# Performance work log

Hardware: AMD Instinct MI355X
Metric: run time of the kernel (lower is better)

## Reference

```python
"""One inference step (1 layer) of a hybrid decoder: parallel head groups of an HGRN2 gated linear recurrence and a chunked gMLP-style spatial-gating mixer, followed by a SwiGLU FFN. Sandwich RMSNorm and adaLN shift/scale/gate from a per-sequence conditioning vector wrap both sub-layers.

Inputs:
  x_prompt (BATCH, SEQ, D_MODEL), x_sample (DEC_BATCH, DEC_SEQ, D_MODEL)
  state_hgrn (DEPTH, DEC_BATCH, H_A, DK_A, DV_A): HGRN2 recurrent state after PAST_LEN tokens
  c_prompt (BATCH, D_MODEL), c_sample (DEC_BATCH, D_MODEL): conditioning vectors
  then the weights (leading DEPTH axis; lb_logits has DEPTH+1 rows).
Returns the tuple:
  y_prompt (BATCH, SEQ, D_MODEL)
  y_sample (DEC_BATCH, DEC_SEQ, D_MODEL)
  state_hgrn_prompt (DEPTH, BATCH, H_A, DK_A, DV_A)      final recurrent state of prompts
  state_hgrn_sample (DEPTH, DEC_BATCH, H_A, DK_A, DV_A)  updated recurrent state of samples
  state_cmlp_v_prompt (DEPTH, BATCH, R_p, H_B, DH_B)    normalised v rows of the chunk holding the last prompt token (R_p = 128 here)
  state_cmlp_v_sample (DEPTH, DEC_BATCH, DEC_SEQ, H_B, DH_B) normalised v rows of the new chunk started at PAST_LEN
"""
import jax, jax.numpy as jnp
from jax import lax

D_MODEL = 1024
BATCH = 8
SEQ = 2048
DEPTH = 1
DEC_BATCH = 128
DEC_SEQ = 8

D_MIX = D_MODEL
D_A = D_MIX // 2
D_B = D_MIX - D_A
H_A = 4
DK_A = D_A // H_A
DV_A = D_A // H_A
H_B = 4
DH_B = D_B // H_B
CMLP_CHUNK = 128
GLA_CHUNK = 64
D_FF = -(-8 * D_MODEL // (3 * 256)) * 256
N_IN = 4 * D_A + 2 * D_B
EPS = 1e-6


def rmsnorm(x, g):
    xf = x.astype(jnp.float32)
    y = xf * lax.rsqrt(jnp.mean(xf * xf, axis=-1, keepdims=True) + EPS)
    return (y * g.astype(jnp.float32)).astype(x.dtype)


def layernorm(x, g, b):
    xf = x.astype(jnp.float32)
    mu = jnp.mean(xf, axis=-1, keepdims=True)
    xc = xf - mu
    y = xc * lax.rsqrt(jnp.mean(xc * xc, axis=-1, keepdims=True) + EPS)
    return (y * g.astype(jnp.float32) + b.astype(jnp.float32)).astype(x.dtype)


def hgrn2_recurrence(q, logf, k, v, s0):
    """Per-token causal S_t = diag(f_t) S_{t-1} + k_t v_t^T, o_t = S_t^T q_t, evaluated blockwise.
    q, logf, k: (B, L, H, K); v: (B, L, H, V); s0: (B, H, K, V) float32."""
    B, L = q.shape[0], q.shape[1]
    C = GLA_CHUNK
    N = -(-L // C)
    pad = N * C - L
    padw = ((0, 0), (0, pad), (0, 0), (0, 0))
    q, logf, k, v = [jnp.pad(a.astype(jnp.float32), padw).reshape((B, N, C) + a.shape[2:])
                     for a in (q, logf, k, v)]
    b = jnp.cumsum(logf, axis=2)
    b_last = b[:, :, -1:]
    qd = q * jnp.exp(b)
    kd = k * jnp.exp(-b)
    causal = jnp.tril(jnp.ones((C, C), dtype=bool))
    scores = jnp.einsum('bnthk,bnshk->bnhts', qd, kd)
    scores = jnp.where(causal, scores, 0.0)
    o_intra = jnp.einsum('bnhts,bnshv->bnthv', scores, v)
    k_end = k * jnp.exp(b_last - b)
    ds = jnp.einsum('bnshk,bnshv->bnhkv', k_end, v)
    decay = jnp.exp(b_last[:, :, 0])

    def step(s, inp):
        d, dsn = inp
        return d[..., None] * s + dsn, s

    s_final, s_start = lax.scan(step, s0, (jnp.moveaxis(decay, 1, 0), jnp.moveaxis(ds, 1, 0)))
    s_start = jnp.moveaxis(s_start, 0, 1)
    o_inter = jnp.einsum('bnthk,bnhkv->bnthv', qd, s_start)
    o = (o_intra + o_inter).reshape(B, N * C, q.shape[3], v.shape[4])[:, :L]
    return o, s_final


def hgrn2_mixer(zq, zf, zi, zg, lb, gnorm_w, s0):
    B, L, _ = zq.shape
    q = zq.reshape(B, L, H_A, DK_A)
    lbh = lb.reshape(H_A, DK_A)
    f = lbh + (1.0 - lbh) * jax.nn.sigmoid(zf.reshape(B, L, H_A, DK_A).astype(jnp.float32))
    logf = jnp.log(f)
    k = 1.0 - f
    v = zi.reshape(B, L, H_A, DV_A)
    o, s_new = hgrn2_recurrence(q, logf, k, v, s0.astype(jnp.float32))
    o = rmsnorm(o, gnorm_w) * jax.nn.silu(zg.reshape(B, L, H_A, DV_A).astype(jnp.float32))
    return o.reshape(B, L, D_A).astype(zq.dtype), s_new


def chunk_mlp_mixer(zu, zv, ln_g, ln_b, w_s, b_s):
    """gMLP spatial gating within 128-position chunks, causal (lower-triangular W_s per group)."""
    B, L, _ = zu.shape
    C = CMLP_CHUNK
    u = jax.nn.gelu(zu).reshape(B, L, H_B, DH_B)
    v = layernorm(jax.nn.gelu(zv), ln_g, ln_b).reshape(B, L, H_B, DH_B)
    N = -(-L // C)
    pad = N * C - L
    vp = jnp.pad(v, ((0, 0), (0, pad), (0, 0), (0, 0))).reshape(B, N, C, H_B, DH_B)
    ws = jnp.where(jnp.tril(jnp.ones((C, C), dtype=bool)), w_s, 0.0)
    mixed = jnp.einsum('hts,bnshd->bnthd', ws, vp) + jnp.transpose(b_s)[None, None, :, :, None]
    mixed = mixed.reshape(B, N * C, H_B, DH_B)[:, :L]
    out = (u * mixed).reshape(B, L, D_B)
    v_rows = v[:, ((L - 1) // C) * C:]
    return out, v_rows


def decoder_layer(x, c, s0, lb, w_ada, b_ada, norm_pre_mix, norm_post_mix, w_in, gnorm_w,
                  ln_v_g, ln_v_b, w_spatial, b_spatial, w_out, norm_pre_ffn, norm_post_ffn,
                  w_gate, w_up, w_down):
    mod = (jax.nn.silu(c) @ w_ada + b_ada)[:, None, :]
    sh1, sc1, g1, sh2, sc2, g2 = jnp.split(mod, 6, axis=-1)
    h = rmsnorm(x, norm_pre_mix) * (1.0 + sc1) + sh1
    z = h @ w_in
    zq, zf, zi, zg, zu, zv = jnp.split(
        z, [D_A, 2 * D_A, 3 * D_A, 4 * D_A, 4 * D_A + D_B], axis=-1)
    oa, s_new = hgrn2_mixer(zq, zf, zi, zg, lb, gnorm_w, s0)
    ob, v_rows = chunk_mlp_mixer(zu, zv, ln_v_g, ln_v_b, w_spatial, b_spatial)
    m = jnp.concatenate([oa, ob], axis=-1) @ w_out
    x = x + g1 * rmsnorm(m, norm_post_mix)
    h2 = rmsnorm(x, norm_pre_ffn) * (1.0 + sc2) + sh2
    f = (jax.nn.silu(h2 @ w_gate) * (h2 @ w_up)) @ w_down
    x = x + g2 * rmsnorm(f, norm_post_ffn)
    return x, s_new, v_rows


def setup_inputs(seed: int = 0) -> dict:
    key = jax.random.key(seed)
    ks = jax.random.split(key, 24)

    def nrm(k, shape, s):
        return s * jax.random.normal(k, shape, jnp.float32)

    return {
        "x_prompt": nrm(ks[0], (BATCH, SEQ, D_MODEL), 1.0),
        "x_sample": nrm(ks[1], (DEC_BATCH, DEC_SEQ, D_MODEL), 1.0),
        "state_hgrn": nrm(ks[2], (DEPTH, DEC_BATCH, H_A, DK_A, DV_A), 0.5),
        "c_prompt": nrm(ks[3], (BATCH, D_MODEL), 1.0),
        "c_sample": nrm(ks[4], (DEC_BATCH, D_MODEL), 1.0),
        "lb_logits": nrm(ks[5], (DEPTH + 1, D_A), 0.1),
        "w_ada": nrm(ks[6], (DEPTH, D_MODEL, 6 * D_MODEL), 0.3 * D_MODEL ** -0.5),
        "b_ada": nrm(ks[7], (DEPTH, 6 * D_MODEL), 0.1),
        "norm_pre_mix": 1.0 + nrm(ks[8], (DEPTH, D_MODEL), 0.1),
        "norm_post_mix": 1.0 + nrm(ks[9], (DEPTH, D_MODEL), 0.1),
        "w_in": nrm(ks[10], (DEPTH, D_MODEL, N_IN), D_MODEL ** -0.5),
        "gnorm_w": 1.0 + nrm(ks[11], (DEPTH, DV_A), 0.1),
        "ln_v_g": 1.0 + nrm(ks[12], (DEPTH, D_B), 0.1),
        "ln_v_b": nrm(ks[13], (DEPTH, D_B), 0.1),
        "w_spatial": nrm(ks[14], (DEPTH, H_B, CMLP_CHUNK, CMLP_CHUNK), CMLP_CHUNK ** -0.5),
        "b_spatial": 1.0 + nrm(ks[15], (DEPTH, H_B, CMLP_CHUNK), 0.1),
        "w_out": nrm(ks[16], (DEPTH, D_MIX, D_MODEL), D_MIX ** -0.5),
        "norm_pre_ffn": 1.0 + nrm(ks[17], (DEPTH, D_MODEL), 0.1),
        "norm_post_ffn": 1.0 + nrm(ks[18], (DEPTH, D_MODEL), 0.1),
        "w_gate": nrm(ks[19], (DEPTH, D_MODEL, D_FF), D_MODEL ** -0.5),
        "w_up": nrm(ks[20], (DEPTH, D_MODEL, D_FF), D_MODEL ** -0.5),
        "w_down": nrm(ks[21], (DEPTH, D_FF, D_MODEL), D_FF ** -0.5),
    }


def reference(x_prompt, x_sample, state_hgrn, c_prompt, c_sample, lb_logits, w_ada, b_ada,
              norm_pre_mix, norm_post_mix, w_in, gnorm_w, ln_v_g, ln_v_b, w_spatial, b_spatial,
              w_out, norm_pre_ffn, norm_post_ffn, w_gate, w_up, w_down):
    lb_all = jnp.cumsum(jax.nn.softmax(lb_logits.astype(jnp.float32), axis=0), axis=0)
    xp, xs = x_prompt, x_sample
    s_p_list, s_s_list, v_p_list, v_s_list = [], [], [], []
    for l in range(DEPTH):
        params = (w_ada[l], b_ada[l], norm_pre_mix[l], norm_post_mix[l], w_in[l], gnorm_w[l],
                  ln_v_g[l], ln_v_b[l], w_spatial[l], b_spatial[l], w_out[l], norm_pre_ffn[l],
                  norm_post_ffn[l], w_gate[l], w_up[l], w_down[l])
        s0_prompt = jnp.zeros((xp.shape[0], H_A, DK_A, DV_A), jnp.float32)
        xp, sp, vp = decoder_layer(xp, c_prompt, s0_prompt, lb_all[l], *params)
        xs, ss, vs = decoder_layer(xs, c_sample, state_hgrn[l], lb_all[l], *params)
        s_p_list.append(sp.astype(x_prompt.dtype))
        s_s_list.append(ss.astype(state_hgrn.dtype))
        v_p_list.append(vp)
        v_s_list.append(vs)
    state_hgrn_prompt = jnp.stack(s_p_list)
    state_hgrn_sample = jnp.stack(s_s_list)
    state_cmlp_v_prompt = jnp.stack(v_p_list)
    state_cmlp_v_sample = jnp.stack(v_s_list)
    return (xp, xs, state_hgrn_prompt, state_hgrn_sample, state_cmlp_v_prompt, state_cmlp_v_sample)
```

## Files before the change

### kernel.hip

```cpp
#define MK_N_LAUNCHES 1
#include <hip/hip_runtime.h>
#include <hip/hip_cooperative_groups.h>
#include <cstdio>
#include <cstdint>
namespace pg8 {
#define PG8_LAS __attribute__((address_space(3)))
typedef unsigned short bf16_t;
typedef short bf16x8 __attribute__((ext_vector_type(8)));
typedef float f32x4 __attribute__((ext_vector_type(4)));
typedef unsigned u32x4 __attribute__((ext_vector_type(4)));
constexpr int BM = 256, BK = 64, HALF = 128, HTB = HALF * BK * 2  , STAGE_BYTES = 8 * HTB, NXCD = 8, WGM = 8;

__host__ __device__ __forceinline__ int lds_byte(int r, int c) { const int st = (r >> 4) * 2 + (c >> 5), rr = r & 15, cc = c & 31, ob = rr * 64 + cc * 2; return st * 1024 + (ob ^ (((ob >> 9) & 1) << 5)); }
__host__ __device__ __forceinline__ void stage_rc(int b, int& R, int& C) { const int st = b / 1024, sb = b % 1024, swz = sb ^ (((sb >> 9) & 1) << 5); R = (st >> 1) * 16 + swz / 64; C = (st & 1) * 32 + (swz % 64) / 2; }
__host__ __device__ __forceinline__ int perm32(int rho) { const int n = rho >> 4, i = rho & 15; return 8 * (i >> 2) + 4 * n + (i & 3); }

struct Unit { int pm, pn; };
struct Gemm { const bf16_t* A; const bf16_t* Bt; int M, N, K; };

struct StaticOrder {
    int nM, nN, nwg, G, c;
    __host__ __device__ void init(int M, int N, int G_, int c_) { nM = M / BM; nN = N / BM; nwg = nM * nN; G = G_; c = c_; }
    __host__ __device__ bool next(int i, Unit& u) const {
        const long L = (long)i * G + c; if (L >= nwg) return false;
// ... 280 lines not shown
__device__ __forceinline__ void transpose_item(const float* W, int K, int N, bf16* WT, int kb, int n0, int drow0, LAS float* scr, int lane) {
    const int k0 = 64 * kb;
#pragma unroll 8
    for (int i = 0; i < 32; ++i) { const int kk = 2 * i + (lane >> 5); scr[kk * 33 + (lane & 31)] = W[(size_t)(k0 + kk) * N + n0 + (lane & 31)]; }
    LDS_WAIT(); asm volatile("" ::: "memory");
    const int c = lane & 7;
#pragma unroll
    for (int j = 0; j < 4; ++j) { const int n = (lane >> 3) + 8 * j; const LAS float* s = scr + (8 * c) * 33 + n;
        v4u o; o.x = pk2(s[0 * 33], s[1 * 33]); o.y = pk2(s[2 * 33], s[3 * 33]); o.z = pk2(s[4 * 33], s[5 * 33]); o.w = pk2(s[6 * 33], s[7 * 33]);
        *(v4u*)(WT + (size_t)(drow0 + n) * K + k0 + 8 * c) = o; }
    LDS_WAIT(); asm volatile("" ::: "memory");
}
__device__ __forceinline__ void phase_p0(const Args& a, const Ctx& C) {
    unsigned char* ws = a.ws;
    { bf16* SC = (bf16*)(ws + WS_SC); const float* cp = a.in[3]; const float* cs = a.in[4];
      for (int e = C.vcu * NTHR + C.tid; e < 144 * DM; e += C.G * NTHR) { const int r = e >> 10; float v = 0.f;
          if (r < NBP) v = silu2_f(cp[e]); else if (r < NSEQ) v = silu2_f(cs[e - NBP * DM]);
          SC[e] = (bf16)f2bf(v); } }
    LAS float* scr = (LAS float*)(C.lds + C.wave * 16384);
    const int gw = C.vcu * NWAVES + C.wave, NGW = C.G * NWAVES;
    constexpr int I_IN = 16 * 96, I_OUT = 16 * 32, I_G = 16 * 88, I_D = 44 * 32, NITEMS = I_IN + I_OUT + 2 * I_G + I_D;
    for (int it = gw; it < NITEMS; it += NGW) {
        int r = it;
        if (r < I_IN) { const int kb = r / 96, n0 = 32 * (r % 96); transpose_item(a.in[10], DM, NIN, (bf16*)(ws + WS_WIN), kb, n0, n0, scr, C.lane); continue; } r -= I_IN;
        if (r < I_OUT) { const int kb = r / 32, n0 = 32 * (r % 32); transpose_item(a.in[16], DM, DM, (bf16*)(ws + WS_WOUT), kb, n0, n0, scr, C.lane); continue; } r -= I_OUT;
        if (r < I_G) { const int kb = r / 88, n0 = 32 * (r % 88); transpose_item(a.in[19], DM, DFF, (bf16*)(ws + WS_WGU), kb, n0, 256 * (n0 >> 7) + (n0 & 127), scr, C.lane); continue; } r -= I_G;
        if (r < I_G) { const int kb = r / 88, n0 = 32 * (r % 88); transpose_item(a.in[20], DM, DFF, (bf16*)(ws + WS_WGU), kb, n0, 256 * (n0 >> 7) + 128 + (n0 & 127), scr, C.lane); continue; } r -= I_G;
        { const int kb = r / 32, n0 = 32 * (r % 32); transpose_item(a.in[21], DFF, DM, (bf16*)(ws + WS_WDN), kb, n0, n0, scr, C.lane); }
    }
}
__device__ __forceinline__ void phase_mod(const Args& a, const Ctx& C) {
    const bf16* SC = (const bf16*)(a.ws + WS_SC); const float* wada = a.in[6]; const float* bada = a.in[7]; float* MOD = (float*)(a.ws + WS_MOD);
    const int i = C.lane & 15, kq = C.lane >> 4;
    for (int it = C.wave * C.G + C.vcu; it < NMOD / 16; it += C.G * NWAVES) {
        const int n0 = it * 16;
        f32x4 acc[9];
#pragma unroll
        for (int rb = 0; rb < 9; ++rb) acc[rb] = (f32x4){0.f, 0.f, 0.f, 0.f};
#pragma unroll 2
        for (int ks = 0; ks < 32; ++ks) {
            const int k0 = ks * 32 + kq * 8;
            const float* wp = wada + (size_t)k0 * NMOD + n0 + i;
            f32x4 w0, w1;
            w0[0] = wp[0]; w0[1] = wp[(size_t)NMOD]; w0[2] = wp[(size_t)2 * NMOD]; w0[3] = wp[(size_t)3 * NMOD];
            w1[0] = wp[(size_t)4 * NMOD]; w1[1] = wp[(size_t)5 * NMOD]; w1[2] = wp[(size_t)6 * NMOD]; w1[3] = wp[(size_t)7 * NMOD];
            const bf16x8 af = pack8(w0, w1);
#pragma unroll
            for (int rb = 0; rb < 9; ++rb) { const bf16x8 bfr = *(const bf16x8*)(SC + (size_t)(rb * 16 + i) * DM + k0); acc[rb] = MFMA16(af, bfr, acc[rb]); }
        }
        const int n = n0 + kq * 4; const f32x4 bias = *(const f32x4*)(bada + n);
#pragma unroll
        for (int rb = 0; rb < 9; ++rb) { const int r = rb * 16 + i; if (r < NSEQ) *(f32x4*)(MOD + (size_t)r * NMOD + n) = acc[rb] + bias; }
    }
}
__device__ __forceinline__ const float* xrow_ptr(const Args& a, int m) { return m < MP ? a.in[0] + (size_t)m * DM : a.in[1] + (size_t)(m - MP) * DM; }
__device__ __forceinline__ int seq_of(int m) { return m < MP ? (m >> 11) : NBP + ((m - MP) >> 3); }
__device__ __forceinline__ void store4bf(bf16* p, f32x4 v) { v2u o; o.x = pg8::cvt_pk_bf16(v[0], v[1]); o.y = pg8::cvt_pk_bf16(v[2], v[3]); *(v2u*)p = o; }
__device__ __forceinline__ f32x4 load4bf(const bf16* p) { const v2u w = *(const v2u*)p; return (f32x4){bflo(w.x), bfhi(w.x), bflo(w.y), bfhi(w.y)}; }
__device__ __forceinline__ void phase_p1(const Args& a, const Ctx& C) {
    const float* MOD = (const float*)(a.ws + WS_MOD); bf16* H = (bf16*)(a.ws + WS_H); const float* npm = a.in[8];
    for (int m = C.vcu * NWAVES + C.wave; m < MT; m += C.G * NWAVES) {
        const float* xr = xrow_ptr(a, m); const float* md = MOD + (size_t)seq_of(m) * NMOD;
        f32x4 v[4]; float ss = 0.f;
#pragma unroll
        for (int j = 0; j < 4; ++j) { v[j] = *(const f32x4*)(xr + 4 * C.lane + 256 * j); ss += (v[j][0] * v[j][0] + v[j][1] * v[j][1]) + (v[j][2] * v[j][2] + v[j][3] * v[j][3]); }
        const float rs = rsqrtf(wave_sum(ss) * (1.f / DM) + EPS);
#pragma unroll
        for (int j = 0; j < 4; ++j) { const int c = 4 * C.lane + 256 * j;
            const f32x4 g = *(const f32x4*)(npm + c), sh = *(const f32x4*)(md + c), sc = *(const f32x4*)(md + DM + c);
            store4bf(H + (size_t)m * DM + c, v[j] * rs * g * (sc + 1.f) + sh); }
    }
}
__device__ __forceinline__ void phase_p5(const Args& a, const Ctx& C) {
    const float* MOD = (const float*)(a.ws + WS_MOD); bf16* H = (bf16*)(a.ws + WS_H); const bf16* MB = (const bf16*)(a.ws + WS_MB);
    const float* npost = a.in[9]; const float* npre = a.in[17];
    for (int m = C.vcu * NWAVES + C.wave; m < MT; m += C.G * NWAVES) {
        const float* xr = xrow_ptr(a, m); const float* md = MOD + (size_t)seq_of(m) * NMOD;
        f32x4 mv[4]; float ss = 0.f;
#pragma unroll
        for (int j = 0; j < 4; ++j) { mv[j] = load4bf(MB + (size_t)m * DM + 4 * C.lane + 256 * j); ss += (mv[j][0] * mv[j][0] + mv[j][1] * mv[j][1]) + (mv[j][2] * mv[j][2] + mv[j][3] * mv[j][3]); }
        const float rs = rsqrtf(wave_sum(ss) * (1.f / DM) + EPS);
        f32x4 x1[4]; float ss2 = 0.f;
#pragma unroll
        for (int j = 0; j < 4; ++j) { const int c = 4 * C.lane + 256 * j;
            const f32x4 xv = *(const f32x4*)(xr + c), g = *(const f32x4*)(npost + c), g1 = *(const f32x4*)(md + 2 * DM + c);
// ... 8 lines not shown
    }
}
__device__ __forceinline__ void phase_p8(const Args& a, const Ctx& C) {
    const float* MOD = (const float*)(a.ws + WS_MOD); const bf16* FB = (const bf16*)(a.ws + WS_FB); const float* npf = a.in[18];
    for (int m = C.vcu * NWAVES + C.wave; m < MT; m += C.G * NWAVES) {
        const float* md = MOD + (size_t)seq_of(m) * NMOD;
        f32x4 fv[4]; float ss = 0.f;
#pragma unroll
        for (int j = 0; j < 4; ++j) { fv[j] = load4bf(FB + (size_t)m * DM + 4 * C.lane + 256 * j); ss += (fv[j][0] * fv[j][0] + fv[j][1] * fv[j][1]) + (fv[j][2] * fv[j][2] + fv[j][3] * fv[j][3]); }
        const float rs = rsqrtf(wave_sum(ss) * (1.f / DM) + EPS);
#pragma unroll
        for (int j = 0; j < 4; ++j) { const int c = 4 * C.lane + 256 * j; float* op = a.out + O_Y + (size_t)m * DM + c;
            const f32x4 x1 = *(const f32x4*)op, g = *(const f32x4*)(npf + c), g2 = *(const f32x4*)(md + 5 * DM + c);
            *(f32x4*)op = x1 + g2 * (fv[j] * rs * g); }
    }
}
constexpr int A_LF = 0, A_LFS = 132, A_PT = 33792, A_QD = 35840, A_KD = 53248, A_KET = 70656, A_VT = 89088, A_PP = 107520, A_LB = 116736;
__device__ __forceinline__ void unpack16(const v4u a, const v4u b, float (&z)[16]) {
    z[0] = bflo(a.x); z[1] = bfhi(a.x); z[2] = bflo(a.y); z[3] = bfhi(a.y); z[4] = bflo(a.z); z[5] = bfhi(a.z); z[6] = bflo(a.w); z[7] = bfhi(a.w);
    z[8] = bflo(b.x); z[9] = bfhi(b.x); z[10] = bflo(b.y); z[11] = bfhi(b.y); z[12] = bflo(b.z); z[13] = bfhi(b.z); z[14] = bflo(b.w); z[15] = bfhi(b.w);
}
__device__ __forceinline__ void hgrn_pass_a(const Args& a, const Ctx& C, int item) {
    const bf16* Z = (const bf16*)(a.ws + WS_Z); float* DS = (float*)(a.ws + WS_DS); float* DEC = (float*)(a.ws + WS_DEC);
    bf16* QDG = (bf16*)((unsigned char*)a.out + OUT_QD); float* OI = (float*)((unsigned char*)a.out + OUT_OI);
    const float* lbl = a.in[5];
    const int bh = item >> 5, n = item & 31, b = bh >> 2, h = bh & 3, tok0 = b * SEQ + n * 64;
    LAS unsigned char* lds = C.lds; LAS float* LF = (LAS float*)(lds + A_LF); LAS float* PT = (LAS float*)(lds + A_PT); LAS float* LB = (LAS float*)(lds + A_LB);
    const int tid = C.tid, w = C.wave, i = C.lane & 15, kq = C.lane >> 4;
    if (tid < 128) { const float l0 = lbl[h * 128 + tid], l1 = lbl[512 + h * 128 + tid]; LB[tid] = rcp_f(1.f + __expf(l1 - l0)); }
    __syncthreads();
    const int t = tid >> 3, c0 = (tid & 7) * 16;
    const bf16* zrow = Z + (size_t)(tok0 + t) * NIN + h * 128 + c0;
    float kk[16];
    { const v4u f0 = *(const v4u*)(zrow + ZF), f1 = *(const v4u*)(zrow + ZF + 8); float z[16]; unpack16(f0, f1, z);
#pragma unroll
      for (int j = 0; j < 16; ++j) { const float lb = LB[c0 + j], sg = sigm_f(z[j]); const float f = lb + (1.f - lb) * sg; kk[j] = (1.f - lb) * (1.f - sg); LF[t * A_LFS + c0 + j] = __logf(f); } }
    __syncthreads();
    { const int k = tid & 127, part = tid >> 7; float run = 0.f;
#pragma unroll
      for (int r = 0; r < 16; ++r) { LAS float* p = LF + (part * 16 + r) * A_LFS + k; run += *p; *p = run; }
      PT[part * 128 + k] = run; }
    __syncthreads();
    { const int k = tid & 127, part = tid >> 7;
      const float off = (part > 0 ? PT[k] : 0.f) + (part > 1 ? PT[128 + k] : 0.f) + (part > 2 ? PT[256 + k] : 0.f);
      if (part > 0) {
#pragma unroll
          for (int r = 0; r < 16; ++r) LF[(part * 16 + r) * A_LFS + k] += off; } }
    __syncthreads();
    { const v4u q0 = *(const v4u*)(zrow + ZQ), q1 = *(const v4u*)(zrow + ZQ + 8), i0 = *(const v4u*)(zrow + ZI), i1 = *(const v4u*)(zrow + ZI + 8);
      float q[16]; unpack16(q0, q1, q);
      float qd[16], kd[16], ke[16];
#pragma unroll
      for (int j = 0; j < 16; ++j) { const float bb = LF[t * A_LFS + c0 + j], bl = LF[63 * A_LFS + c0 + j];
          qd[j] = q[j] * __expf(bb); kd[j] = kk[j] * __expf(-bb); ke[j] = kk[j] * __expf(bl - bb);
          if (t == 63) DEC[(size_t)item * 128 + c0 + j] = __expf(bl); }
      v4u o0, o1;
      o0.x = pg8::cvt_pk_bf16(qd[0], qd[1]); o0.y = pg8::cvt_pk_bf16(qd[2], qd[3]); o0.z = pg8::cvt_pk_bf16(qd[4], qd[5]); o0.w = pg8::cvt_pk_bf16(qd[6], qd[7]);
      o1.x = pg8::cvt_pk_bf16(qd[8], qd[9]); o1.y = pg8::cvt_pk_bf16(qd[10], qd[11]); o1.z = pg8::cvt_pk_bf16(qd[12], qd[13]); o1.w = pg8::cvt_pk_bf16(qd[14], qd[15]);
      *(LAS v4u*)(lds + A_QD + t * 272 + c0 * 2) = o0; *(LAS v4u*)(lds + A_QD + t * 272 + c0 * 2 + 16) = o1;
      bf16* qg = QDG + (size_t)(tok0 + t) * 512 + h * 128 + c0; *(v4u*)qg = o0; *(v4u*)(qg + 8) = o1;
      o0.x = pg8::cvt_pk_bf16(kd[0], kd[1]); o0.y = pg8::cvt_pk_bf16(kd[2], kd[3]); o0.z = pg8::cvt_pk_bf16(kd[4], kd[5]); o0.w = pg8::cvt_pk_bf16(kd[6], kd[7]);
      o1.x = pg8::cvt_pk_bf16(kd[8], kd[9]); o1.y = pg8::cvt_pk_bf16(kd[10], kd[11]); o1.z = pg8::cvt_pk_bf16(kd[12], kd[13]); o1.w = pg8::cvt_pk_bf16(kd[14], kd[15]);
      *(LAS v4u*)(lds + A_KD + t * 272 + c0 * 2) = o0; *(LAS v4u*)(lds + A_KD + t * 272 + c0 * 2 + 16) = o1;
      const unsigned vi[8] = {i0.x, i0.y, i0.z, i0.w, i1.x, i1.y, i1.z, i1.w};
#pragma unroll
      for (int j = 0; j < 16; ++j) {
          *(LAS unsigned short*)(lds + A_KET + (c0 + j) * 144 + t * 2) = (unsigned short)f2bf(ke[j]);
          *(LAS unsigned short*)(lds + A_VT + (c0 + j) * 144 + t * 2) = (unsigned short)((j & 1) ? (vi[j >> 1] >> 16) : (vi[j >> 1] & 0xffffu)); } }
    __syncthreads();
    { const int tb = w >> 1;
#pragma unroll
      for (int e = 0; e < 2; ++e) { const int sb = 2 * (w & 1) + e; f32x4 acc = (f32x4){0.f, 0.f, 0.f, 0.f};
#pragma unroll
          for (int ks = 0; ks < 4; ++ks) { const bf16x8 A = *(const LAS bf16x8*)(lds + A_KD + (16 * sb + i) * 272 + (ks * 32 + kq * 8) * 2), B = *(const LAS bf16x8*)(lds + A_QD + (16 * tb + i) * 272 + (ks * 32 + kq * 8) * 2);
              acc = MFMA16(A, B, acc); }
          const int tt = 16 * tb + i, s0 = 16 * sb + kq * 4;
          v2u o; o.x = pg8::cvt_pk_bf16(s0 <= tt ? acc[0] : 0.f, s0 + 1 <= tt ? acc[1] : 0.f); o.y = pg8::cvt_pk_bf16(s0 + 2 <= tt ? acc[2] : 0.f, s0 + 3 <= tt ? acc[3] : 0.f);
          *(LAS v2u*)(lds + A_PP + tt * 144 + s0 * 2) = o; } }
    { bf16x8 A2[2];
#pragma unroll
      for (int sc = 0; sc < 2; ++sc) A2[sc] = *(const LAS bf16x8*)(lds + A_KET + (16 * w + i) * 144 + (sc * 32 + kq * 8) * 2);
#pragma unroll
      for (int vb = 0; vb < 8; ++vb) { f32x4 acc = (f32x4){0.f, 0.f, 0.f, 0.f};
#pragma unroll
          for (int sc = 0; sc < 2; ++sc) { const bf16x8 B = *(const LAS bf16x8*)(lds + A_VT + (16 * vb + i) * 144 + (sc * 32 + kq * 8) * 2); acc = MFMA16(A2[sc], B, acc); }
          *(f32x4*)(DS + (size_t)item * 16384 + (16 * vb + i) * 128 + 16 * w + kq * 4) = acc; } }
    __syncthreads();
    { bf16x8 A3[2];
#pragma unroll
      for (int sc = 0; sc < 2; ++sc) A3[sc] = *(const LAS bf16x8*)(lds + A_VT + (16 * w + i) * 144 + (sc * 32 + kq * 8) * 2);
#pragma unroll
      for (int tb = 0; tb < 4; ++tb) { f32x4 acc = (f32x4){0.f, 0.f, 0.f, 0.f};
#pragma unroll
          for (int sc = 0; sc < 2; ++sc) { const bf16x8 B = *(const LAS bf16x8*)(lds + A_PP + (16 * tb + i) * 144 + (sc * 32 + kq * 8) * 2); acc = MFMA16(A3[sc], B, acc); }
          *(f32x4*)(OI + (size_t)(tok0 + 16 * tb + i) * 512 + h * 128 + 16 * w + kq * 4) = acc; } }
    __syncthreads();
}
__device__ __forceinline__ void hgrn_sample(const Args& a, const Ctx& C, int item) {
    const bf16* Z = (const bf16*)(a.ws + WS_Z); bf16* H = (bf16*)(a.ws + WS_H); const float* lbl = a.in[5]; const float* gnw = a.in[11];
    const int b = item >> 2, h = item & 3, m0 = MP + b * DSEQ, tid = C.tid;
    LAS float* F8 = (LAS float*)C.lds; LAS float* K8 = F8 + 1024; LAS float* Q8 = F8 + 2048; LAS float* V8 = F8 + 3072; LAS float* OP = F8 + 4096;
    for (int idx = tid; idx < 1024; idx += NTHR) { const int t = idx >> 7, k = idx & 127; const bf16* zr = Z + (size_t)(m0 + t) * NIN + h * 128 + k;
        const float l0 = lbl[h * 128 + k], l1 = lbl[512 + h * 128 + k], lb = rcp_f(1.f + __expf(l1 - l0));
        const float sg = sigm_f(bflo(zr[ZF])); F8[idx] = lb + (1.f - lb) * sg; K8[idx] = (1.f - lb) * (1.f - sg); Q8[idx] = bflo(zr[ZQ]); V8[idx] = bflo(zr[ZI]); }
    __syncthreads();
    const int v = tid & 127, kp = tid >> 7;
    const size_t sbase = ((size_t)item * 128 + kp * 32) * 128 + v;
    const float* s0 = a.in[2] + sbase;
    float S[32];
#pragma unroll
    for (int r = 0; r < 32; ++r) S[r] = s0[(size_t)r * 128];
#pragma unroll 1
    for (int t = 0; t < DSEQ; ++t) { const float vt = V8[t * 128 + v]; float o = 0.f;
#pragma unroll
        for (int r4 = 0; r4 < 8; ++r4) { const f32x4 f = *(const LAS f32x4*)(F8 + t * 128 + kp * 32 + r4 * 4), kx = *(const LAS f32x4*)(K8 + t * 128 + kp * 32 + r4 * 4), qx = *(const LAS f32x4*)(Q8 + t * 128 + kp * 32 + r4 * 4);
#pragma unroll
            for (int e = 0; e < 4; ++e) { S[r4 * 4 + e] = f[e] * S[r4 * 4 + e] + kx[e] * vt; o += S[r4 * 4 + e] * qx[e]; } }
        OP[(t * 4 + kp) * 128 + v] = o; }
    float* so = a.out + O_SS + sbase;
#pragma unroll
    for (int r = 0; r < 32; ++r) so[(size_t)r * 128] = S[r];
    __syncthreads();
    { const int t = C.wave, l = C.lane;
      const float o0 = (OP[(t * 4 + 0) * 128 + l] + OP[(t * 4 + 1) * 128 + l]) + (OP[(t * 4 + 2) * 128 + l] + OP[(t * 4 + 3) * 128 + l]);
      const float o1 = (OP[(t * 4 + 0) * 128 + 64 + l] + OP[(t * 4 + 1) * 128 + 64 + l]) + (OP[(t * 4 + 2) * 128 + 64 + l] + OP[(t * 4 + 3) * 128 + 64 + l]);
      const float rs = rsqrtf(wave_sum(o0 * o0 + o1 * o1) * (1.f / 128.f) + EPS);
      const bf16* zg = Z + (size_t)(m0 + t) * NIN + ZG + h * 128; bf16* hp = H + (size_t)(m0 + t) * DM + h * 128;
      hp[l] = (bf16)f2bf(o0 * rs * gnw[l] * silu2_f(bflo(zg[l]))); hp[64 + l] = (bf16)f2bf(o1 * rs * gnw[64 + l] * silu2_f(bflo(zg[64 + l]))); }
    __syncthreads();
}
__device__ __forceinline__ void cmlp_prompt(const Args& a, const Ctx& C, int item) {
    const bf16* Z = (const bf16*)(a.ws + WS_Z); bf16* H = (bf16*)(a.ws + WS_H);
    const float* lng = a.in[12]; const float* lnb = a.in[13]; const float* wsp = a.in[14]; const float* bsp = a.in[15];
    const int g = item & 3, c = (item >> 2) & 15, b = item >> 6, tok0 = b * SEQ + c * 128;
    LAS unsigned char* lds = C.lds; const int tid = C.tid, w = C.wave, i = C.lane & 15, kq = C.lane >> 4;
    { const int s = tid >> 2, part = tid & 3;
      const bf16* zr = Z + (size_t)(tok0 + s) * NIN + ZV + part * 128; float s1 = 0.f, s2 = 0.f;
#pragma unroll 4
      for (int q = 0; q < 16; ++q) { const v4u wv = *(const v4u*)(zr + q * 8); const unsigned u4[4] = {wv.x, wv.y, wv.z, wv.w};
#pragma unroll
          for (int e = 0; e < 4; ++e) { const float x0 = gelu_f(bflo(u4[e])), x1 = gelu_f(bfhi(u4[e])); s1 += x0 + x1; s2 += x0 * x0 + x1 * x1; } }
      s1 += __shfl_xor(s1, 1); s2 += __shfl_xor(s2, 1); s1 += __shfl_xor(s1, 2); s2 += __shfl_xor(s2, 2);
      const float mean = s1 * (1.f / 512.f), var = fmaxf(s2 * (1.f / 512.f) - mean * mean, 0.f), rstd = rsqrtf(var + EPS);
      const bf16* zr2 = Z + (size_t)(tok0 + s) * NIN + ZV + g * 128 + part * 32;
      float* vout = a.out + O_VP + ((size_t)(b * 128 + s)) * 512 + g * 128 + part * 32;
#pragma unroll
      for (int q = 0; q < 4; ++q) { const v4u wv = *(const v4u*)(zr2 + q * 8); const unsigned u4[4] = {wv.x, wv.y, wv.z, wv.w};
          const int d0 = part * 32 + q * 8; float vv[8];
#pragma unroll
          for (int e = 0; e < 4; ++e) { vv[2 * e] = gelu_f(bflo(u4[e])); vv[2 * e + 1] = gelu_f(bfhi(u4[e])); }
          const f32x4 ga = *(const f32x4*)(lng + g * 128 + d0), gb = *(const f32x4*)(lng + g * 128 + d0 + 4), ba = *(const f32x4*)(lnb + g * 128 + d0), bb = *(const f32x4*)(lnb + g * 128 + d0 + 4);
#pragma unroll
          for (int e = 0; e < 8; ++e) { vv[e] = (vv[e] - mean) * rstd * (e < 4 ? ga[e & 3] : gb[e & 3]) + (e < 4 ? ba[e & 3] : bb[e & 3]);
              *(LAS unsigned short*)(lds + (d0 + e) * 272 + s * 2) = (unsigned short)f2bf(vv[e]); }
          if (c == 15) { *(f32x4*)(vout + q * 8) = (f32x4){vv[0], vv[1], vv[2], vv[3]}; *(f32x4*)(vout + q * 8 + 4) = (f32x4){vv[4], vv[5], vv[6], vv[7]}; } } }
    __syncthreads();
    { f32x4 acc[8];
#pragma unroll
      for (int db = 0; db < 8; ++db) acc[db] = (f32x4){0.f, 0.f, 0.f, 0.f};
      const int t = 16 * w + i, nks = (w >> 1) + 1;
      const float* wr = wsp + (size_t)g * 16384 + (size_t)t * 128 + kq * 8;
      for (int ks = 0; ks < nks; ++ks) { f32x4 b0 = *(const f32x4*)(wr + ks * 32), b1 = *(const f32x4*)(wr + ks * 32 + 4); const int sb = ks * 32 + kq * 8;
#pragma unroll
          for (int e = 0; e < 4; ++e) { b0[e] = (sb + e <= t) ? b0[e] : 0.f; b1[e] = (sb + 4 + e <= t) ? b1[e] : 0.f; }
          const bf16x8 B = pack8(b0, b1);
#pragma unroll
          for (int db = 0; db < 8; ++db) { const bf16x8 A = *(const LAS bf16x8*)(lds + (16 * db + i) * 272 + (ks * 32 + kq * 8) * 2); acc[db] = MFMA16(A, B, acc[db]); } }
      const float bs = bsp[g * 128 + t];
      const bf16* zu = Z + (size_t)(tok0 + t) * NIN + ZU + g * 128 + kq * 4; bf16* hp = H + (size_t)(tok0 + t) * DM + 512 + g * 128 + kq * 4;
#pragma unroll
      for (int db = 0; db < 8; ++db) { const f32x4 u = load4bf(zu + 16 * db);
          store4bf(hp + 16 * db, (f32x4){gelu_f(u[0]) * (acc[db][0] + bs), gelu_f(u[1]) * (acc[db][1] + bs), gelu_f(u[2]) * (acc[db][2] + bs), gelu_f(u[3]) * (acc[db][3] + bs)}); } }
    __syncthreads();
}
__device__ __forceinline__ void cmlp_sample(const Args& a, const Ctx& C, int b) {
    const bf16* Z = (const bf16*)(a.ws + WS_Z); bf16* H = (bf16*)(a.ws + WS_H);
    const float* lng = a.in[12]; const float* lnb = a.in[13]; const float* wsp = a.in[14]; const float* bsp = a.in[15];
    const int m0 = MP + b * DSEQ, col = C.tid, g = col >> 7;
    LAS float* RED = (LAS float*)C.lds;
    float x[8];
#pragma unroll
    for (int t = 0; t < 8; ++t) x[t] = gelu_f(bflo(Z[(size_t)(m0 + t) * NIN + ZV + col]));
#pragma unroll
    for (int t = 0; t < 8; ++t) { const float s1 = wave_sum(x[t]), s2 = wave_sum(x[t] * x[t]); if (C.lane == 0) { RED[C.wave * 16 + t] = s1; RED[C.wave * 16 + 8 + t] = s2; } }
    __syncthreads();
    const float lg = lng[col], lb = lnb[col];
    float v[8];
#pragma unroll
    for (int t = 0; t < 8; ++t) { float s1 = 0.f, s2 = 0.f;
#pragma unroll
        for (int ww = 0; ww < 8; ++ww) { s1 += RED[ww * 16 + t]; s2 += RED[ww * 16 + 8 + t]; }
        const float mean = s1 * (1.f / 512.f), var = fmaxf(s2 * (1.f / 512.f) - mean * mean, 0.f), rstd = rsqrtf(var + EPS);
        v[t] = (x[t] - mean) * rstd * lg + lb;
        a.out[O_VS + ((size_t)(b * DSEQ + t)) * 512 + col] = v[t]; }
#pragma unroll
    for (int t = 0; t < 8; ++t) { float mix = bsp[g * 128 + t];
#pragma unroll
        for (int s = 0; s <= t; ++s) mix += wsp[(size_t)g * 16384 + t * 128 + s] * v[s];
        const float u = gelu_f(bflo(Z[(size_t)(m0 + t) * NIN + ZU + col]));
        H[(size_t)(m0 + t) * DM + 512 + col] = (bf16)f2bf(u * mix); }
    __syncthreads();
}
__device__ __forceinline__ void phase_m1(const Args& a, const Ctx& C) {
    constexpr int N_A = NBP * 4 * 32, N_S = NBS * 4, N_C = NBP * 16 * 4, N_D = NBS;
    for (int it = C.vcu; it < N_A + N_S + N_C + N_D; it += C.G) {
        if (it < N_A) hgrn_pass_a(a, C, it);
        else if (it < N_A + N_S) hgrn_sample(a, C, it - N_A);
        else if (it < N_A + N_S + N_C) cmlp_prompt(a, C, it - N_A - N_S);
        else cmlp_sample(a, C, it - N_A - N_S - N_C);
    }
}
__device__ __forceinline__ void phase_m2(const Args& a, const Ctx& C) {
    float* DS = (float*)(a.ws + WS_DS); const float* DEC = (const float*)(a.ws + WS_DEC);
    for (int e = C.vcu * NTHR + C.tid; e < 32 * 4096; e += C.G * NTHR) {
        const int bh = e >> 12, idx = e & 4095, v = idx >> 5, k4 = (idx & 31) * 4;
        f32x4 S = (f32x4){0.f, 0.f, 0.f, 0.f};
        float* p = DS + (size_t)bh * 32 * 16384 + v * 128 + k4; const float* dp = DEC + (size_t)bh * 32 * 128 + k4;
#pragma unroll 8
        for (int n = 0; n < 32; ++n) { const f32x4 ds = *(const f32x4*)(p + (size_t)n * 16384), dc = *(const f32x4*)(dp + n * 128);
            *(f32x4*)(p + (size_t)n * 16384) = S; S = dc * S + ds; }
        float* so = a.out + O_SP + (size_t)bh * 16384 + v;
#pragma unroll
        for (int c = 0; c < 4; ++c) so[(size_t)(k4 + c) * 128] = S[c];
    }
}
__device__ __forceinline__ void hgrn_pass_c(const Args& a, const Ctx& C, int item) {
    const bf16* Z = (const bf16*)(a.ws + WS_Z); bf16* H = (bf16*)(a.ws + WS_H); const float* DS = (const float*)(a.ws + WS_DS);
    const bf16* QDG = (const bf16*)((unsigned char*)a.out + OUT_QD); const float* OI = (const float*)((unsigned char*)a.out + OUT_OI); const float* gnw = a.in[11];
    const int bh = item >> 5, n = item & 31, b = bh >> 2, h = bh & 3, tok0 = b * SEQ + n * 64;
    const int w = C.wave, tb = w & 3, vh = w >> 2, i = C.lane & 15, kq = C.lane >> 4;
    f32x4 acc[4];
#pragma unroll
    for (int vb = 0; vb < 4; ++vb) acc[vb] = (f32x4){0.f, 0.f, 0.f, 0.f};
    const int t = 16 * tb + i;
    const bf16* qp = QDG + (size_t)(tok0 + t) * 512 + h * 128 + kq * 8;
    const float* sp = DS + (size_t)item * 16384 + (size_t)(64 * vh + i) * 128 + kq * 8;
#pragma unroll
    for (int ks = 0; ks < 4; ++ks) { const bf16x8 B = *(const bf16x8*)(qp + ks * 32);
#pragma unroll
        for (int vb = 0; vb < 4; ++vb) { const float* p = sp + vb * 16 * 128 + ks * 32; const bf16x8 A = pack8(*(const f32x4*)p, *(const f32x4*)(p + 4)); acc[vb] = MFMA16(A, B, acc[vb]); } }
    float ss = 0.f; f32x4 o[4];
#pragma unroll
    for (int vb = 0; vb < 4; ++vb) { const int v0 = 64 * vh + 16 * vb + kq * 4; o[vb] = acc[vb] + *(const f32x4*)(OI + (size_t)(tok0 + t) * 512 + h * 128 + v0);
        ss += (o[vb][0] * o[vb][0] + o[vb][1] * o[vb][1]) + (o[vb][2] * o[vb][2] + o[vb][3] * o[vb][3]); }
    ss += __shfl_xor(ss, 16); ss += __shfl_xor(ss, 32);
    LAS float* SS = (LAS float*)C.lds;
    if (C.lane < 16) SS[w * 16 + C.lane] = ss;
    __syncthreads();
    const float rs = rsqrtf((SS[w * 16 + i] + SS[(w ^ 4) * 16 + i]) * (1.f / 128.f) + EPS);
#pragma unroll
    for (int vb = 0; vb < 4; ++vb) { const int v0 = 64 * vh + 16 * vb + kq * 4; const f32x4 gw = *(const f32x4*)(gnw + v0), zg = load4bf(Z + (size_t)(tok0 + t) * NIN + ZG + h * 128 + v0);
        store4bf(H + (size_t)(tok0 + t) * DM + h * 128 + v0, (f32x4){o[vb][0] * rs * gw[0] * silu2_f(zg[0]), o[vb][1] * rs * gw[1] * silu2_f(zg[1]), o[vb][2] * rs * gw[2] * silu2_f(zg[2]), o[vb][3] * rs * gw[3] * silu2_f(zg[3])}); }
    __syncthreads();
}
__device__ __forceinline__ void phase_m3(const Args& a, const Ctx& C) {
    for (int it = C.vcu; it < NBP * 4 * 32; it += C.G) hgrn_pass_c(a, C, it);
}

__global__ void __launch_bounds__(NTHR, 2) mk_fwd(Args args) {
    extern __shared__ __attribute__((aligned(16))) unsigned char lds_raw[];
    Ctx C;
    C.lds = (LAS unsigned char*)lds_raw;
    C.tid = threadIdx.x; C.lane = C.tid & 63; C.wave = __builtin_amdgcn_readfirstlane(C.tid >> 6);
    C.G = gridDim.x; { const int bx = blockIdx.x; C.vcu = (C.G % 8 == 0) ? (bx % 8) * (C.G / 8) + bx / 8 : bx; }
    volatile LAS unsigned* MISC = (volatile LAS unsigned*)(C.lds + MISC_OFF);
    for (int u = C.tid; u < (LDS_BYTES - LDSCTL_OFF) / 4; u += NTHR) ((LAS unsigned*)(C.lds + LDSCTL_OFF))[u] = 0u;
    __syncthreads();
    unsigned* barw = (unsigned*)(args.ws + WS_CTL) + CW_BAR;
    const int lo = args.ph_lo, hi = args.ph_hi;
    const bool multi = (hi - lo) > 1;
    XcdBarrier bar; bar.bar = barw; bar.x = 0; bar.st = nullptr;
    if (multi) bar = xcd_barrier_post(barw, MISC + 8);
    if (args.use_cg) cg::this_grid().sync();
#define IN(k) (lo <= (k) && (k) < hi)
#define SEAM(k) do { if (IN(k) && IN((k) + 1)) xcd_barrier(bar); } while (0)
    bf16* H = (bf16*)(args.ws + WS_H); bf16* Zb = (bf16*)(args.ws + WS_Z);
    if (IN(0)) { phase_p0(args, C); SEAM(0); }
    if (IN(1)) { phase_mod(args, C); SEAM(1); }
    if (IN(2)) { phase_p1(args, C); SEAM(2); }
    if (IN(3)) { pg8::Gemm g{H, (const bf16*)(args.ws + WS_WIN), MT, NIN, DM}; pg8::StaticOrder S; S.init(MT, NIN, C.G, (int)blockIdx.x);
        pg8::EpiStore E{Zb, NIN};
        pg8::gemm_phase<pg8::EpiStore, pg8::StaticOrder, true, true>(C.lds, g, S, E); SEAM(3); }
    if (IN(4)) { phase_m1(args, C); SEAM(4); }
    if (IN(5)) { phase_m2(args, C); SEAM(5); }
// ... 42 lines not shown
```

Measured before the change: 874.1 us.

## Split adaLN projection over K across waves and hoist global loads in mixer passes

The conditioning-modulation GEMM now assigns one output strip per workgroup, with each wave covering a slice of K, and reduces the partial sums through LDS, which spreads the work across more CUs. Several HGRN and cMLP passes issue their global loads (z rows, spatial weights, gate values, initial state) earlier so latency overlaps with other work. The sample cMLP path is revectorised to one wave per token using wide loads and LDS-staged v rows. These changes add LDS traffic, barriers and register pressure in exchange.

```diff
diff --git a/kernel.hip b/kernel.hip
--- a/kernel.hip
+++ b/kernel.hip
@@ -336,14 +336,15 @@
 __device__ __forceinline__ void phase_mod(const Args& a, const Ctx& C) {
     const bf16* SC = (const bf16*)(a.ws + WS_SC); const float* wada = a.in[6]; const float* bada = a.in[7]; float* MOD = (float*)(a.ws + WS_MOD);
     const int i = C.lane & 15, kq = C.lane >> 4;
-    for (int it = C.wave * C.G + C.vcu; it < NMOD / 16; it += C.G * NWAVES) {
-        const int n0 = it * 16;
+    LAS f32x4* RED = (LAS f32x4*)C.lds;
+    for (int strip = C.vcu; strip < NMOD / 16; strip += C.G) {
+        const int n0 = strip * 16;
         f32x4 acc[9];
 #pragma unroll
         for (int rb = 0; rb < 9; ++rb) acc[rb] = (f32x4){0.f, 0.f, 0.f, 0.f};
 #pragma unroll 2
-        for (int ks = 0; ks < 32; ++ks) {
-            const int k0 = ks * 32 + kq * 8;
+        for (int kk = 0; kk < 4; ++kk) {
+            const int k0 = (C.wave * 4 + kk) * 32 + kq * 8;
             const float* wp = wada + (size_t)k0 * NMOD + n0 + i;
             f32x4 w0, w1;
             w0[0] = wp[0]; w0[1] = wp[(size_t)NMOD]; w0[2] = wp[(size_t)2 * NMOD]; w0[3] = wp[(size_t)3 * NMOD];
@@ -352,9 +353,15 @@
 #pragma unroll
             for (int rb = 0; rb < 9; ++rb) { const bf16x8 bfr = *(const bf16x8*)(SC + (size_t)(rb * 16 + i) * DM + k0); acc[rb] = MFMA16(af, bfr, acc[rb]); }
         }
-        const int n = n0 + kq * 4; const f32x4 bias = *(const f32x4*)(bada + n);
-#pragma unroll
-        for (int rb = 0; rb < 9; ++rb) { const int r = rb * 16 + i; if (r < NSEQ) *(f32x4*)(MOD + (size_t)r * NMOD + n) = acc[rb] + bias; }
+#pragma unroll
+        for (int rb = 0; rb < 9; ++rb) RED[(C.wave * 9 + rb) * 64 + C.lane] = acc[rb];
+        __syncthreads();
+        for (int slot = C.tid; slot < 9 * 64; slot += NTHR) { const int rb = slot >> 6, ln = slot & 63, r = rb * 16 + (ln & 15), n = n0 + (ln >> 4) * 4;
+            f32x4 sum = *(const f32x4*)(bada + n);
+#pragma unroll
+            for (int ww = 0; ww < 8; ++ww) sum += RED[(ww * 9 + rb) * 64 + ln];
+            if (r < NSEQ) *(f32x4*)(MOD + (size_t)r * NMOD + n) = sum; }
+        __syncthreads();
     }
 }
 __device__ __forceinline__ const float* xrow_ptr(const Args& a, int m) { return m < MP ? a.in[0] + (size_t)m * DM : a.in[1] + (size_t)(m - MP) * DM; }
@@ -429,7 +436,9 @@
     const int t = tid >> 3, c0 = (tid & 7) * 16;
     const bf16* zrow = Z + (size_t)(tok0 + t) * NIN + h * 128 + c0;
     float kk[16];
-    { const v4u f0 = *(const v4u*)(zrow + ZF), f1 = *(const v4u*)(zrow + ZF + 8); float z[16]; unpack16(f0, f1, z);
+    const v4u f0 = *(const v4u*)(zrow + ZF), f1 = *(const v4u*)(zrow + ZF + 8);
+    const v4u q0 = *(const v4u*)(zrow + ZQ), q1 = *(const v4u*)(zrow + ZQ + 8), i0 = *(const v4u*)(zrow + ZI), i1 = *(const v4u*)(zrow + ZI + 8);
+    { float z[16]; unpack16(f0, f1, z);
 #pragma unroll
       for (int j = 0; j < 16; ++j) { const float lb = LB[c0 + j], sg = sigm_f(z[j]); const float f = lb + (1.f - lb) * sg; kk[j] = (1.f - lb) * (1.f - sg); LF[t * A_LFS + c0 + j] = __logf(f); } }
     __syncthreads();
@@ -444,8 +453,7 @@
 #pragma unroll
           for (int r = 0; r < 16; ++r) LF[(part * 16 + r) * A_LFS + k] += off; } }
     __syncthreads();
-    { const v4u q0 = *(const v4u*)(zrow + ZQ), q1 = *(const v4u*)(zrow + ZQ + 8), i0 = *(const v4u*)(zrow + ZI), i1 = *(const v4u*)(zrow + ZI + 8);
-      float q[16]; unpack16(q0, q1, q);
+    { float q[16]; unpack16(q0, q1, q);
       float qd[16], kd[16], ke[16];
 #pragma unroll
       for (int j = 0; j < 16; ++j) { const float bb = LF[t * A_LFS + c0 + j], bl = LF[63 * A_LFS + c0 + j];
@@ -497,16 +505,16 @@
     const bf16* Z = (const bf16*)(a.ws + WS_Z); bf16* H = (bf16*)(a.ws + WS_H); const float* lbl = a.in[5]; const float* gnw = a.in[11];
     const int b = item >> 2, h = item & 3, m0 = MP + b * DSEQ, tid = C.tid;
     LAS float* F8 = (LAS float*)C.lds; LAS float* K8 = F8 + 1024; LAS float* Q8 = F8 + 2048; LAS float* V8 = F8 + 3072; LAS float* OP = F8 + 4096;
-    for (int idx = tid; idx < 1024; idx += NTHR) { const int t = idx >> 7, k = idx & 127; const bf16* zr = Z + (size_t)(m0 + t) * NIN + h * 128 + k;
-        const float l0 = lbl[h * 128 + k], l1 = lbl[512 + h * 128 + k], lb = rcp_f(1.f + __expf(l1 - l0));
-        const float sg = sigm_f(bflo(zr[ZF])); F8[idx] = lb + (1.f - lb) * sg; K8[idx] = (1.f - lb) * (1.f - sg); Q8[idx] = bflo(zr[ZQ]); V8[idx] = bflo(zr[ZI]); }
-    __syncthreads();
     const int v = tid & 127, kp = tid >> 7;
     const size_t sbase = ((size_t)item * 128 + kp * 32) * 128 + v;
     const float* s0 = a.in[2] + sbase;
     float S[32];
 #pragma unroll
     for (int r = 0; r < 32; ++r) S[r] = s0[(size_t)r * 128];
+    for (int idx = tid; idx < 1024; idx += NTHR) { const int t = idx >> 7, k = idx & 127; const bf16* zr = Z + (size_t)(m0 + t) * NIN + h * 128 + k;
+        const float l0 = lbl[h * 128 + k], l1 = lbl[512 + h * 128 + k], lb = rcp_f(1.f + __expf(l1 - l0));
+        const float sg = sigm_f(bflo(zr[ZF])); F8[idx] = lb + (1.f - lb) * sg; K8[idx] = (1.f - lb) * (1.f - sg); Q8[idx] = bflo(zr[ZQ]); V8[idx] = bflo(zr[ZI]); }
+    __syncthreads();
 #pragma unroll 1
     for (int t = 0; t < DSEQ; ++t) { const float vt = V8[t * 128 + v]; float o = 0.f;
 #pragma unroll
@@ -531,6 +539,20 @@
     const float* lng = a.in[12]; const float* lnb = a.in[13]; const float* wsp = a.in[14]; const float* bsp = a.in[15];
     const int g = item & 3, c = (item >> 2) & 15, b = item >> 6, tok0 = b * SEQ + c * 128;
     LAS unsigned char* lds = C.lds; const int tid = C.tid, w = C.wave, i = C.lane & 15, kq = C.lane >> 4;
+    const int t = 16 * w + i, nks = (w >> 1) + 1;
+    bf16x8 Bf[4]; v2u zuv[8]; float bs;
+    { const float* wr = wsp + (size_t)g * 16384 + (size_t)t * 128 + kq * 8;
+#pragma unroll
+      for (int ks = 0; ks < 4; ++ks) { f32x4 b0 = (f32x4){0.f, 0.f, 0.f, 0.f}, b1 = b0;
+          if (ks < nks) { b0 = *(const f32x4*)(wr + ks * 32); b1 = *(const f32x4*)(wr + ks * 32 + 4); }
+          const int sb = ks * 32 + kq * 8;
+#pragma unroll
+          for (int e = 0; e < 4; ++e) { b0[e] = (sb + e <= t) ? b0[e] : 0.f; b1[e] = (sb + 4 + e <= t) ? b1[e] : 0.f; }
+          Bf[ks] = pack8(b0, b1); }
+      bs = bsp[g * 128 + t];
+      const bf16* zu = Z + (size_t)(tok0 + t) * NIN + ZU + g * 128 + kq * 4;
+#pragma unroll
+      for (int db = 0; db < 8; ++db) zuv[db] = *(const v2u*)(zu + 16 * db); }
     { const int s = tid >> 2, part = tid & 3;
       const bf16* zr = Z + (size_t)(tok0 + s) * NIN + ZV + part * 128; float s1 = 0.f, s2 = 0.f;
 #pragma unroll 4
@@ -555,47 +577,44 @@
     { f32x4 acc[8];
 #pragma unroll
       for (int db = 0; db < 8; ++db) acc[db] = (f32x4){0.f, 0.f, 0.f, 0.f};
-      const int t = 16 * w + i, nks = (w >> 1) + 1;
-      const float* wr = wsp + (size_t)g * 16384 + (size_t)t * 128 + kq * 8;
-      for (int ks = 0; ks < nks; ++ks) { f32x4 b0 = *(const f32x4*)(wr + ks * 32), b1 = *(const f32x4*)(wr + ks * 32 + 4); const int sb = ks * 32 + kq * 8;
-#pragma unroll
-          for (int e = 0; e < 4; ++e) { b0[e] = (sb + e <= t) ? b0[e] : 0.f; b1[e] = (sb + 4 + e <= t) ? b1[e] : 0.f; }
-          const bf16x8 B = pack8(b0, b1);
-#pragma unroll
-          for (int db = 0; db < 8; ++db) { const bf16x8 A = *(const LAS bf16x8*)(lds + (16 * db + i) * 272 + (ks * 32 + kq * 8) * 2); acc[db] = MFMA16(A, B, acc[db]); } }
-      const float bs = bsp[g * 128 + t];
-      const bf16* zu = Z + (size_t)(tok0 + t) * NIN + ZU + g * 128 + kq * 4; bf16* hp = H + (size_t)(tok0 + t) * DM + 512 + g * 128 + kq * 4;
-#pragma unroll
-      for (int db = 0; db < 8; ++db) { const f32x4 u = load4bf(zu + 16 * db);
+#pragma unroll
+      for (int ks = 0; ks < 4; ++ks) if (ks < nks) {
+#pragma unroll
+          for (int db = 0; db < 8; ++db) { const bf16x8 A = *(const LAS bf16x8*)(lds + (16 * db + i) * 272 + (ks * 32 + kq * 8) * 2); acc[db] = MFMA16(A, Bf[ks], acc[db]); } }
+      bf16* hp = H + (size_t)(tok0 + t) * DM + 512 + g * 128 + kq * 4;
+#pragma unroll
+      for (int db = 0; db < 8; ++db) { const f32x4 u = (f32x4){bflo(zuv[db].x), bfhi(zuv[db].x), bflo(zuv[db].y), bfhi(zuv[db].y)};
           store4bf(hp + 16 * db, (f32x4){gelu_f(u[0]) * (acc[db][0] + bs), gelu_f(u[1]) * (acc[db][1] + bs), gelu_f(u[2]) * (acc[db][2] + bs), gelu_f(u[3]) * (acc[db][3] + bs)}); } }
     __syncthreads();
 }
 __device__ __forceinline__ void cmlp_sample(const Args& a, const Ctx& C, int b) {
     const bf16* Z = (const bf16*)(a.ws + WS_Z); bf16* H = (bf16*)(a.ws + WS_H);
     const float* lng = a.in[12]; const float* lnb = a.in[13]; const float* wsp = a.in[14]; const float* bsp = a.in[15];
-    const int m0 = MP + b * DSEQ, col = C.tid, g = col >> 7;
-    LAS float* RED = (LAS float*)C.lds;
-    float x[8];
-#pragma unroll
-    for (int t = 0; t < 8; ++t) x[t] = gelu_f(bflo(Z[(size_t)(m0 + t) * NIN + ZV + col]));
-#pragma unroll
-    for (int t = 0; t < 8; ++t) { const float s1 = wave_sum(x[t]), s2 = wave_sum(x[t] * x[t]); if (C.lane == 0) { RED[C.wave * 16 + t] = s1; RED[C.wave * 16 + 8 + t] = s2; } }
-    __syncthreads();
-    const float lg = lng[col], lb = lnb[col];
-    float v[8];
-#pragma unroll
-    for (int t = 0; t < 8; ++t) { float s1 = 0.f, s2 = 0.f;
-#pragma unroll
-        for (int ww = 0; ww < 8; ++ww) { s1 += RED[ww * 16 + t]; s2 += RED[ww * 16 + 8 + t]; }
-        const float mean = s1 * (1.f / 512.f), var = fmaxf(s2 * (1.f / 512.f) - mean * mean, 0.f), rstd = rsqrtf(var + EPS);
-        v[t] = (x[t] - mean) * rstd * lg + lb;
-        a.out[O_VS + ((size_t)(b * DSEQ + t)) * 512 + col] = v[t]; }
-#pragma unroll
-    for (int t = 0; t < 8; ++t) { float mix = bsp[g * 128 + t];
-#pragma unroll
-        for (int s = 0; s <= t; ++s) mix += wsp[(size_t)g * 16384 + t * 128 + s] * v[s];
-        const float u = gelu_f(bflo(Z[(size_t)(m0 + t) * NIN + ZU + col]));
-        H[(size_t)(m0 + t) * DM + 512 + col] = (bf16)f2bf(u * mix); }
+    const int m0 = MP + b * DSEQ, t = C.wave, c0 = C.lane * 8, g = c0 >> 7;
+    LAS float* VS = (LAS float*)C.lds;
+    const bf16* zr = Z + (size_t)(m0 + t) * NIN;
+    const v4u zv = *(const v4u*)(zr + ZV + c0), zu = *(const v4u*)(zr + ZU + c0);
+    const f32x4 lg0 = *(const f32x4*)(lng + c0), lg1 = *(const f32x4*)(lng + c0 + 4), lb0 = *(const f32x4*)(lnb + c0), lb1 = *(const f32x4*)(lnb + c0 + 4);
+    float x[8] = {gelu_f(bflo(zv.x)), gelu_f(bfhi(zv.x)), gelu_f(bflo(zv.y)), gelu_f(bfhi(zv.y)), gelu_f(bflo(zv.z)), gelu_f(bfhi(zv.z)), gelu_f(bflo(zv.w)), gelu_f(bfhi(zv.w))};
+    float s1 = 0.f, s2 = 0.f;
+#pragma unroll
+    for (int e = 0; e < 8; ++e) { s1 += x[e]; s2 += x[e] * x[e]; }
+    s1 = wave_sum(s1); s2 = wave_sum(s2);
+    const float mean = s1 * (1.f / 512.f), var = fmaxf(s2 * (1.f / 512.f) - mean * mean, 0.f), rstd = rsqrtf(var + EPS);
+    f32x4 v0, v1;
+#pragma unroll
+    for (int e = 0; e < 4; ++e) { v0[e] = (x[e] - mean) * rstd * lg0[e] + lb0[e]; v1[e] = (x[4 + e] - mean) * rstd * lg1[e] + lb1[e]; }
+    float* vo = a.out + O_VS + ((size_t)(b * DSEQ + t)) * 512 + c0; *(f32x4*)vo = v0; *(f32x4*)(vo + 4) = v1;
+    *(LAS f32x4*)(VS + t * 512 + c0) = v0; *(LAS f32x4*)(VS + t * 512 + c0 + 4) = v1;
+    __syncthreads();
+    const float bs = bsp[g * 128 + t];
+    f32x4 m0v = (f32x4){bs, bs, bs, bs}, m1v = m0v;
+    const float* wrow = wsp + (size_t)g * 16384 + t * 128;
+    for (int s = 0; s <= t; ++s) { const float w = wrow[s]; m0v += w * *(const LAS f32x4*)(VS + s * 512 + c0); m1v += w * *(const LAS f32x4*)(VS + s * 512 + c0 + 4); }
+    v4u o;
+    o.x = pg8::cvt_pk_bf16(gelu_f(bflo(zu.x)) * m0v[0], gelu_f(bfhi(zu.x)) * m0v[1]); o.y = pg8::cvt_pk_bf16(gelu_f(bflo(zu.y)) * m0v[2], gelu_f(bfhi(zu.y)) * m0v[3]);
+    o.z = pg8::cvt_pk_bf16(gelu_f(bflo(zu.z)) * m1v[0], gelu_f(bfhi(zu.z)) * m1v[1]); o.w = pg8::cvt_pk_bf16(gelu_f(bflo(zu.w)) * m1v[2], gelu_f(bfhi(zu.w)) * m1v[3]);
+    *(v4u*)(H + (size_t)(m0 + t) * DM + 512 + c0) = o;
     __syncthreads();
 }
 __device__ __forceinline__ void phase_m1(const Args& a, const Ctx& C) {
@@ -632,13 +651,17 @@
     const int t = 16 * tb + i;
     const bf16* qp = QDG + (size_t)(tok0 + t) * 512 + h * 128 + kq * 8;
     const float* sp = DS + (size_t)item * 16384 + (size_t)(64 * vh + i) * 128 + kq * 8;
+    f32x4 oi[4], gwv[4]; v2u zgv[4];
+#pragma unroll
+    for (int vb = 0; vb < 4; ++vb) { const int v0 = 64 * vh + 16 * vb + kq * 4; oi[vb] = *(const f32x4*)(OI + (size_t)(tok0 + t) * 512 + h * 128 + v0);
+        gwv[vb] = *(const f32x4*)(gnw + v0); zgv[vb] = *(const v2u*)(Z + (size_t)(tok0 + t) * NIN + ZG + h * 128 + v0); }
 #pragma unroll
     for (int ks = 0; ks < 4; ++ks) { const bf16x8 B = *(const bf16x8*)(qp + ks * 32);
 #pragma unroll
         for (int vb = 0; vb < 4; ++vb) { const float* p = sp + vb * 16 * 128 + ks * 32; const bf16x8 A = pack8(*(const f32x4*)p, *(const f32x4*)(p + 4)); acc[vb] = MFMA16(A, B, acc[vb]); } }
     float ss = 0.f; f32x4 o[4];
 #pragma unroll
-    for (int vb = 0; vb < 4; ++vb) { const int v0 = 64 * vh + 16 * vb + kq * 4; o[vb] = acc[vb] + *(const f32x4*)(OI + (size_t)(tok0 + t) * 512 + h * 128 + v0);
+    for (int vb = 0; vb < 4; ++vb) { o[vb] = acc[vb] + oi[vb];
         ss += (o[vb][0] * o[vb][0] + o[vb][1] * o[vb][1]) + (o[vb][2] * o[vb][2] + o[vb][3] * o[vb][3]); }
     ss += __shfl_xor(ss, 16); ss += __shfl_xor(ss, 32);
     LAS float* SS = (LAS float*)C.lds;
@@ -646,7 +669,7 @@
     __syncthreads();
     const float rs = rsqrtf((SS[w * 16 + i] + SS[(w ^ 4) * 16 + i]) * (1.f / 128.f) + EPS);
 #pragma unroll
-    for (int vb = 0; vb < 4; ++vb) { const int v0 = 64 * vh + 16 * vb + kq * 4; const f32x4 gw = *(const f32x4*)(gnw + v0), zg = load4bf(Z + (size_t)(tok0 + t) * NIN + ZG + h * 128 + v0);
+    for (int vb = 0; vb < 4; ++vb) { const int v0 = 64 * vh + 16 * vb + kq * 4; const f32x4 gw = gwv[vb], zg = (f32x4){bflo(zgv[vb].x), bfhi(zgv[vb].x), bflo(zgv[vb].y), bfhi(zgv[vb].y)};
         store4bf(H + (size_t)(tok0 + t) * DM + h * 128 + v0, (f32x4){o[vb][0] * rs * gw[0] * silu2_f(zg[0]), o[vb][1] * rs * gw[1] * silu2_f(zg[1]), o[vb][2] * rs * gw[2] * silu2_f(zg[2]), o[vb][3] * rs * gw[3] * silu2_f(zg[3])}); }
     __syncthreads();
 }
```

Measured after the change: 848.5 us. -2.9%, faster.
